# Optimization experiments

Hardware: AMD Instinct MI355X
Metric: run time of the kernel (lower is better)

The kernel has to match this reference:

```python
"""Interleaved hybrid decoder trunk: four pre-norm residual layers; layer i uses token mixer (i mod 4) and every layer ends with a gated ConvFFN.
Mixers: 0 multi-scale causal pooling (PoolFormer), 1 diagonal complex SSM (S5), 2 RG-LRU recurrent block (Hawk/Griffin), 3 stick-breaking attention with QK-norm.
Input x: (BATCH, SEQ, D_MODEL) float32. Output: (BATCH, SEQ, D_MODEL).
"""
import math
import jax, jax.numpy as jnp
from jax import lax

D_MODEL = 1024
BATCH = 16
SEQ = 2048
DEPTH = 4

N_MIXERS = 4
EPS = 1e-6
POOL_WINDOWS = (2, 4, 8, 16)
POOL_GROUP = D_MODEL // len(POOL_WINDOWS)
S5_GROUP = 16
S5_GROUPS = D_MODEL // S5_GROUP
S5_STATE = 64
S5_DT_MIN = 1e-3
S5_DT_MAX = 1e-1
LRU_WIDTH = D_MODEL
LRU_BLOCKS = 4
LRU_BLOCK = LRU_WIDTH // LRU_BLOCKS
LRU_CONV = 4
LRU_C = 8.0
SB_HEADS = 16
SB_HEAD_DIM = D_MODEL // SB_HEADS
SB_Q_BLOCK = 128
FFN_HIDDEN = 2816
FFN_CONV = 3


def n_layers_of(m):
    return len(range(m, DEPTH, N_MIXERS))


def rms_norm(x, g):
    xf = x.astype(jnp.float32)
    y = xf * lax.rsqrt(jnp.mean(xf * xf, axis=-1, keepdims=True) + EPS)
    return (y * g.astype(jnp.float32)).astype(x.dtype)


def causal_depthwise_conv(x, w, b):
    k_width = w.shape[0]
    seq = x.shape[1]
    xp = jnp.pad(x, ((0, 0), (k_width - 1, 0), (0, 0)))
    y = b
    for k in range(k_width):
        y = y + w[k] * xp[:, k:k + seq]
    return y


def linear_scan_combine(left, right):
    a_l, b_l = left
    a_r, b_r = right
    return a_r * a_l, a_r * b_l + b_r


def pool_mixer(x, w, b, scale):
    bsz, seq, _ = x.shape
    xf = x.astype(jnp.float32)
    cs = jnp.pad(jnp.cumsum(xf, axis=1), ((0, 0), (1, 0), (0, 0)))
    pos = jnp.arange(seq)
    groups = []
    for gi, w_len in enumerate(POOL_WINDOWS):
        c = cs[..., gi * POOL_GROUP:(gi + 1) * POOL_GROUP]
        lo = jnp.maximum(pos + 1 - w_len, 0)
        window_sum = c[:, 1:] - jnp.take(c, lo, axis=1)
        count = (pos + 1 - lo).astype(jnp.float32)[:, None]
        groups.append(window_sum / count - xf[..., gi * POOL_GROUP:(gi + 1) * POOL_GROUP])
    d = jnp.stack(groups, axis=2)
    y = jnp.einsum('bsgc,gcd->bsgd', d, w.astype(jnp.float32)).reshape(bsz, seq, D_MODEL) + b
    return (scale * y).astype(x.dtype)


def s5_mixer(x, lam_re, lam_im, log_dt, b_re, b_im, c_re, c_im, d_skip, w_out, b_out):
    f32 = jnp.float32
    bsz, seq, _ = x.shape
    xf = x.astype(f32)
    u = xf.reshape(bsz, seq, S5_GROUPS, S5_GROUP)
    lam = lax.complex(jnp.minimum(lam_re.astype(f32), -1e-4), lam_im.astype(f32))
    dt = jnp.exp(log_dt.astype(f32))[:, None]
    lam_bar = jnp.exp(lam * dt)
    b_bar = ((lam_bar - 1.0) / lam)[..., None] * lax.complex(b_re.astype(f32), b_im.astype(f32))
    bu = lax.complex(jnp.einsum('bsgh,gph->bsgp', u, jnp.real(b_bar)),
                     jnp.einsum('bsgh,gph->bsgp', u, jnp.imag(b_bar)))
    a = jnp.broadcast_to(lam_bar, (seq,) + lam_bar.shape)[None]
    _, states = lax.associative_scan(linear_scan_combine, (a, bu), axis=1)
    y = (jnp.einsum('bsgp,ghp->bsgh', jnp.real(states), c_re.astype(f32))
         - jnp.einsum('bsgp,ghp->bsgh', jnp.imag(states), c_im.astype(f32)))
    y = y.reshape(bsz, seq, D_MODEL) + d_skip.astype(f32) * xf
    y = jax.nn.gelu(y).astype(x.dtype)
    val, gate = jnp.split(y @ w_out + b_out, 2, axis=-1)
    return val * jax.nn.sigmoid(gate)


def rglru_mixer(x, w_in, conv_w, conv_b, w_a, b_a, w_x, b_x, lam, w_out):
    f32 = jnp.float32
    bsz, seq, _ = x.shape
    gate_branch, rec = jnp.split(x @ w_in, 2, axis=-1)
    rec = causal_depthwise_conv(rec, conv_w, conv_b).astype(f32)
    rb = rec.reshape(bsz, seq, LRU_BLOCKS, LRU_BLOCK)
    r = jax.nn.sigmoid(jnp.einsum('bsnc,ncd->bsnd', rb, w_a.astype(f32)).reshape(bsz, seq, LRU_WIDTH) + b_a)
    i = jax.nn.sigmoid(jnp.einsum('bsnc,ncd->bsnd', rb, w_x.astype(f32)).reshape(bsz, seq, LRU_WIDTH) + b_x)
    log_a = -LRU_C * r * jax.nn.softplus(-lam.astype(f32))
    a = jnp.exp(log_a)
    mult = jnp.sqrt(-jnp.expm1(2.0 * log_a))
    _, h = lax.associative_scan(linear_scan_combine, (a, mult * (i * rec)), axis=1)
    y = jax.nn.gelu(gate_branch.astype(f32)) * h
    return y.astype(x.dtype) @ w_out


def stick_breaking_mixer(x, w_qkv, q_g, k_g, w_o):
    bsz, seq, _ = x.shape
    q, k, v = jnp.split(x @ w_qkv, 3, axis=-1)
    to_heads = lambda t: t.reshape(bsz, seq, SB_HEADS, SB_HEAD_DIM).transpose(0, 2, 1, 3)
    q = rms_norm(to_heads(q), q_g)
    k = rms_norm(to_heads(k), k_g)
    v = to_heads(v)
    scale = 1.0 / math.sqrt(SB_HEAD_DIM)
    outs = []
    for start in range(0, seq, SB_Q_BLOCK):
        end = start + SB_Q_BLOCK
        kb, vb = k[:, :, :end], v[:, :, :end]
        z = jnp.einsum('bhtd,bhsd->bhts', q[:, :, start:end], kb).astype(jnp.float32) * scale
        t_pos = start + jnp.arange(SB_Q_BLOCK)[:, None]
        s_pos = jnp.arange(end)[None, :]
        mask = s_pos < t_pos
        log_1m_beta = jnp.where(mask, jax.nn.log_sigmoid(-z), 0.0)
        rest = lax.cumsum(log_1m_beta, axis=3, reverse=True) - log_1m_beta
        att = jnp.where(mask, jnp.exp(jax.nn.log_sigmoid(z) + rest), 0.0)
        outs.append(jnp.einsum('bhts,bhsd->bhtd', att.astype(v.dtype), vb))
    o = jnp.concatenate(outs, axis=2).transpose(0, 2, 1, 3).reshape(bsz, seq, D_MODEL)
    return o @ w_o


def conv_ffn(x, w_in, conv_w, conv_b, w_out):
    h = causal_depthwise_conv(x @ w_in, conv_w, conv_b)
    val, gate = jnp.split(h, 2, axis=-1)
    return (jax.nn.silu(gate) * val) @ w_out


def setup_inputs(seed: int = 0) -> dict:
    key = jax.random.key(seed)
    ks = iter(jax.random.split(key, 40))
    nrm = lambda shape, std: jax.random.normal(next(ks), shape, jnp.float32) * std
    gain = lambda shape: 1.0 + nrm(shape, 0.02)
    nA, nB, nC, nD = (n_layers_of(m) for m in range(N_MIXERS))
    G, P, H = S5_GROUPS, S5_STATE, S5_GROUP
    a0 = jax.random.uniform(next(ks), (nC, LRU_WIDTH), jnp.float32, 0.9, 0.999)
    return {
        "x": nrm((BATCH, SEQ, D_MODEL), 1.0),
        "norm_mix_g": gain((DEPTH, D_MODEL)),
        "norm_ffn_g": gain((DEPTH, D_MODEL)),
        "pool_w": nrm((nA, len(POOL_WINDOWS), POOL_GROUP, POOL_GROUP), POOL_GROUP ** -0.5),
        "pool_b": nrm((nA, D_MODEL), 0.01),
        "pool_scale": 1.0 + nrm((nA, D_MODEL), 0.1),
        "s5_lam_re": -0.5 + nrm((nA * 0 + nB, G, P), 0.01),
        "s5_lam_im": math.pi * jnp.arange(P, dtype=jnp.float32) + nrm((nB, G, P), 0.01),
        "s5_log_dt": jax.random.uniform(next(ks), (nB, G), jnp.float32, math.log(S5_DT_MIN), math.log(S5_DT_MAX)),
        "s5_b_re": nrm((nB, G, P, H), (2 * H) ** -0.5),
        "s5_b_im": nrm((nB, G, P, H), (2 * H) ** -0.5),
        "s5_c_re": nrm((nB, G, H, P), P ** -0.5),
        "s5_c_im": nrm((nB, G, H, P), P ** -0.5),
        "s5_d": nrm((nB, D_MODEL), 1.0),
        "s5_w_out": nrm((nB, D_MODEL, 2 * D_MODEL), D_MODEL ** -0.5),
        "s5_b_out": nrm((nB, 2 * D_MODEL), 0.01),
        "lru_w_in": nrm((nC, D_MODEL, 2 * LRU_WIDTH), D_MODEL ** -0.5),
        "lru_conv_w": nrm((nC, LRU_CONV, LRU_WIDTH), LRU_CONV ** -0.5),
        "lru_conv_b": nrm((nC, LRU_WIDTH), 0.01),
        "lru_w_a": nrm((nC, LRU_BLOCKS, LRU_BLOCK, LRU_BLOCK), LRU_BLOCK ** -0.5),
        "lru_b_a": nrm((nC, LRU_WIDTH), 0.01),
        "lru_w_x": nrm((nC, LRU_BLOCKS, LRU_BLOCK, LRU_BLOCK), LRU_BLOCK ** -0.5),
        "lru_b_x": nrm((nC, LRU_WIDTH), 0.01),
        "lru_lam": jnp.log(a0) - jnp.log1p(-a0),
        "lru_w_out": nrm((nC, LRU_WIDTH, D_MODEL), LRU_WIDTH ** -0.5),
        "sb_w_qkv": nrm((nD, D_MODEL, 3 * D_MODEL), D_MODEL ** -0.5),
        "sb_q_g": gain((nD, SB_HEAD_DIM)),
        "sb_k_g": gain((nD, SB_HEAD_DIM)),
        "sb_w_o": nrm((nD, D_MODEL, D_MODEL), D_MODEL ** -0.5),
        "ffn_w_in": nrm((DEPTH, D_MODEL, 2 * FFN_HIDDEN), D_MODEL ** -0.5),
        "ffn_conv_w": nrm((DEPTH, FFN_CONV, 2 * FFN_HIDDEN), FFN_CONV ** -0.5),
        "ffn_conv_b": nrm((DEPTH, 2 * FFN_HIDDEN), 0.01),
        "ffn_w_out": nrm((DEPTH, FFN_HIDDEN, D_MODEL), FFN_HIDDEN ** -0.5),
    }


def reference(x, norm_mix_g, norm_ffn_g,
              pool_w, pool_b, pool_scale,
              s5_lam_re, s5_lam_im, s5_log_dt, s5_b_re, s5_b_im, s5_c_re, s5_c_im, s5_d, s5_w_out, s5_b_out,
              lru_w_in, lru_conv_w, lru_conv_b, lru_w_a, lru_b_a, lru_w_x, lru_b_x, lru_lam, lru_w_out,
              sb_w_qkv, sb_q_g, sb_k_g, sb_w_o,
              ffn_w_in, ffn_conv_w, ffn_conv_b, ffn_w_out):
    for layer in range(DEPTH):
        m, j = layer % N_MIXERS, layer // N_MIXERS
        h = rms_norm(x, norm_mix_g[layer])
        if m == 0:
            y = pool_mixer(h, pool_w[j], pool_b[j], pool_scale[j])
        elif m == 1:
            y = s5_mixer(h, s5_lam_re[j], s5_lam_im[j], s5_log_dt[j], s5_b_re[j], s5_b_im[j],
                         s5_c_re[j], s5_c_im[j], s5_d[j], s5_w_out[j], s5_b_out[j])
        elif m == 2:
            y = rglru_mixer(h, lru_w_in[j], lru_conv_w[j], lru_conv_b[j], lru_w_a[j], lru_b_a[j],
                            lru_w_x[j], lru_b_x[j], lru_lam[j], lru_w_out[j])
        else:
            y = stick_breaking_mixer(h, sb_w_qkv[j], sb_q_g[j], sb_k_g[j], sb_w_o[j])
        x = x + y.astype(x.dtype)
        f = conv_ffn(rms_norm(x, norm_ffn_g[layer]), ffn_w_in[layer], ffn_conv_w[layer], ffn_conv_b[layer], ffn_w_out[layer])
        x = x + f.astype(x.dtype)
    return x
```

## Files before the change

### kernel.hip

```cpp
#include <hip/hip_runtime.h>
#include <hip/hip_cooperative_groups.h>
#include <cstdio>
#include <cstring>
namespace cg = cooperative_groups;

#define LAS __attribute__((address_space(3)))
typedef unsigned short bf16_t;
typedef short bf16x8 __attribute__((ext_vector_type(8)));
typedef short bf16x4 __attribute__((ext_vector_type(4)));
typedef float f32x4 __attribute__((ext_vector_type(4)));
typedef float f32x16 __attribute__((ext_vector_type(16)));
typedef unsigned u32x4 __attribute__((ext_vector_type(4)));
typedef unsigned u32x2 __attribute__((ext_vector_type(2)));

constexpr int T = 32768, D = 1024, SEQ = 2048, FH = 2816, F2 = 5632;
constexpr int NTHREADS = 512;
constexpr int LDS_BYTES = 147456;
constexpr int XCH_OFF = 131072, MISC_OFF = 131072 + 8192;
constexpr size_t MiB = 1u << 20;
constexpr size_t WS_WPOOL = 1 * MiB, WS_WS5 = 2 * MiB, WS_WLIN = 6 * MiB, WS_WGATE = 10 * MiB, WS_WLOUT = 11 * MiB,
                 WS_WQKV = 13 * MiB, WS_WWO = 19 * MiB, WS_WF1 = 21 * MiB, WS_WF2 = 65 * MiB,
                 WS_HN = 96 * MiB, WS_BIG = 160 * MiB, WS_RAW = 480 * MiB, WS_END = 492 * MiB;
constexpr size_t ACT = 64 * MiB;

typedef __bf16 bf16v2_t __attribute__((ext_vector_type(2)));
__device__ __forceinline__ unsigned cvt_pk_bf16(float lo, float hi) { const bf16v2_t v = {(__bf16)lo, (__bf16)hi}; return __builtin_bit_cast(unsigned, v); }
__device__ __forceinline__ float bf2f(unsigned short b) { return __uint_as_float(((unsigned)b) << 16); }
__device__ __forceinline__ float bflo(unsigned w) { return __uint_as_float(w << 16); }
__device__ __forceinline__ float bfhi(unsigned w) { return __uint_as_float(w & 0xffff0000u); }
__device__ __forceinline__ float sigmoidf_(float x) { return __builtin_amdgcn_rcpf(1.0f + __expf(-x)); }
__device__ __forceinline__ float gelu_tanh(float x) { const float k = 1.5957691216f * (x + 0.044715f * x * x * x); return x * __builtin_amdgcn_rcpf(1.0f + __expf(-k)); }
__device__ __forceinline__ float wave_sum(float v) {
#pragma unroll
    for (int o = 1; o < 64; o <<= 1) v += __shfl_xor(v, o);
    return v;
}
__device__ __forceinline__ int otid() { int t = threadIdx.x; asm volatile("" : "+v"(t)); return t; }
template <int CTRL> __device__ __forceinline__ float dpp_upd(float old, float src) {
    return __int_as_float(__builtin_amdgcn_update_dpp(__float_as_int(old), __float_as_int(src), CTRL, 0xf, 0xf, false));
}
template <int CTRL> __device__ __forceinline__ float dpp0(float src) { return __int_as_float(__builtin_amdgcn_update_dpp(0, __float_as_int(src), CTRL, 0xf, 0xf, true)); }
__device__ __forceinline__ void conv_taps(float& h, float cur, float prev, float w1, float w0, float w1m, float w0m) {
    asm("s_nop 1\n\t"
        "v_fmac_f32_dpp %0, %1, %3 row_shr:1 row_mask:0xf bank_mask:0xf bound_ctrl:1\n\t"
        "v_fmac_f32_dpp %0, %1, %4 row_shr:2 row_mask:0xf bank_mask:0xf bound_ctrl:1\n\t"
        "v_fmac_f32_dpp %0, %2, %5 row_ror:1 row_mask:0xf bank_mask:0xf\n\t"
        "v_fmac_f32_dpp %0, %2, %6 row_ror:2 row_mask:0xf bank_mask:0xf"
        : "+v"(h) : "v"(cur), "v"(prev), "v"(w1), "v"(w0), "v"(w1m), "v"(w0m));
}
__device__ __forceinline__ float prev1(float prev, float cur) { const float t = dpp_upd<0x121>(0.f, prev); return dpp_upd<0x111>(t, cur); }
__device__ __forceinline__ float prev2(float prev, float cur) { const float t = dpp_upd<0x122>(0.f, prev); return dpp_upd<0x112>(t, cur); }

namespace pg8 {
constexpr int BM = 256, BK = 64, HALF = 128, HTB = HALF * BK * 2, STAGE_BYTES = 8 * HTB, NXCD = 8, WGM = 8;
__host__ __device__ __forceinline__ int lds_byte(int r, int c) { const int st = (r >> 4) * 2 + (c >> 5), rr = r & 15, cc = c & 31, ob = rr * 64 + cc * 2; return st * 1024 + (ob ^ (((ob >> 9) & 1) << 5)); }
__host__ __device__ __forceinline__ void stage_rc(int b, int& R, int& C) { const int st = b / 1024, sb = b % 1024, swz = sb ^ (((sb >> 9) & 1) << 5); R = (st >> 1) * 16 + swz / 64; C = (st & 1) * 32 + (swz % 64) / 2; }
__host__ __device__ __forceinline__ int perm32(int rho) { const int n = rho >> 4, i = rho & 15; return 8 * (i >> 2) + 4 * n + (i & 3); }
struct Unit { int pm, pn; };
struct Gemm { const bf16_t* A; const bf16_t* Bt; int M, N, K, lda, ldb, a_shift, a_step; };
struct StaticOrder {
    int nM, nN, nwg, G, c;
    __device__ __forceinline__ void init(int M, int N, int G_, int c_) { nM = M / BM; nN = N / BM; nwg = nM * nN; G = G_; c = c_; }
    __device__ __forceinline__ bool next(int i, Unit& u) const {
        const long L = (long)i * G + c; if (L >= nwg) return false;
        int wgid = (int)L; { const int q = nwg / NXCD, r = nwg % NXCD, xcd = wgid % NXCD, off = wgid / NXCD; wgid = (xcd < r ? xcd * (q + 1) : r * (q + 1) + (xcd - r) * q) + off; }
        const int nig = WGM * nN, gid = wgid / nig, fm = gid * WGM, gsz = (nM - fm) < WGM ? (nM - fm) : WGM;
        u.pm = fm + ((wgid % nig) % gsz); u.pn = (wgid % nig) / gsz; return true;
    }
};
template <class Epi>
__device__ __forceinline__ void gemm_phase(LAS unsigned char* lds, const Gemm g, const StaticOrder& S, const Epi& E) {
    int tid_ = threadIdx.x; asm volatile("" : "+v"(tid_));
    const int tid = tid_, wid = __builtin_amdgcn_readfirstlane(tid >> 6), lane = tid & 63, wr = wid >> 2, wc = wid & 3, fr = lane & 15, fq = lane >> 4;
    const int K = g.K, nt = K / BK;
    unsigned voffA[2], voffB[2];
#pragma unroll
    for (int i = 0; i < 2; ++i) { int R, C; stage_rc(tid * 16 + i * 8192, R, C); const int Rb = Epi::PERM ? ((R & ~31) + perm32(R & 31)) : R;
        voffA[i] = (unsigned)(R * g.lda + C) * 2u; voffB[i] = (unsigned)(Rb * g.ldb + C) * 2u; }
    const size_t kstep = (size_t)(BK * 2);
    const size_t hstepA = (size_t)HALF * g.lda * 2, hstepB = (size_t)HALF * g.ldb * 2;
    const size_t tstepA = 2 * hstepA, tstepB = 2 * hstepB;
    const unsigned ldsw = (unsigned)wid * 1024u;
    const int aoff = lds_byte(wr * 64 + fr, fq * 8), boff = lds_byte(wc * 32 + fr, fq * 8);
#define PG8_SA(b, h) (((b) * 2 + (h)) * HTB)
#define PG8_SB(b, h) ((4 + (b) * 2 + (h)) * HTB)
#define PG8_STAGE(bufoff, gbase, voff) do { _Pragma("unroll") for (int _i = 0; _i < 2; ++_i) \
        __builtin_amdgcn_global_load_lds((const unsigned*)((const char*)(gbase) + (voff)[_i]), (LAS unsigned*)(lds + (bufoff) + ldsw + _i * 8192), 16, 0, 0); } while (0)
#define PG8_LDA(dst, b, h) do { _Pragma("unroll") for (int m = 0; m < 4; ++m) _Pragma("unroll") for (int k = 0; k < 2; ++k) dst[m][k] = *(const LAS bf16x8*)(lds + PG8_SA(b, h) + aoff + m * 2048 + k * 1024); } while (0)
#define PG8_LDB(dst, b, h) do { _Pragma("unroll") for (int n = 0; n < 2; ++n) _Pragma("unroll") for (int k = 0; k < 2; ++k) dst[n][k] = *(const LAS bf16x8*)(lds + PG8_SB(b, h) + boff + n * 2048 + k * 1024); } while (0)
#define PG8_MMA(ai, bj, At, Bt) do { __builtin_amdgcn_s_setprio(1); _Pragma("unroll") for (int m = 0; m < 4; ++m) _Pragma("unroll") for (int n = 0; n < 2; ++n) _Pragma("unroll") for (int k = 0; k < 2; ++k) \
        acc[ai][bj][m][n] = __builtin_amdgcn_mfma_f32_16x16x32_bf16(Bt[n][k], At[m][k], acc[ai][bj][m][n], 0, 0, 0); __builtin_amdgcn_s_setprio(0); } while (0)
#define PG8_WAIT_V(n) asm volatile("s_waitcnt vmcnt(" #n ")" ::: "memory")
#define PG8_WAIT_L(n) asm volatile("s_waitcnt lgkmcnt(" #n ")" ::: "memory")
#define PG8_BAR __builtin_amdgcn_s_barrier()
#define PG8_SCHED __builtin_amdgcn_sched_barrier(0)
    Unit cur, nxt; int ui = 0;
    if (!S.next(0, cur)) return;
    f32x4 acc[2][2][4][2];
#pragma unroll
    for (int a = 0; a < 2; ++a)
#pragma unroll
        for (int b = 0; b < 2; ++b)
#pragma unroll
            for (int m = 0; m < 4; ++m)
#pragma unroll
                for (int n = 0; n < 2; ++n) acc[a][b][m][n] = (f32x4){0.f, 0.f, 0.f, 0.f};
    bf16x8 At[4][2], B0[2][2], B1[2][2];
    const char* cA = (const char*)g.A + (size_t)cur.pm * tstepA + (size_t)(cur.pn >> g.a_shift) * g.a_step; const char* cB = (const char*)g.Bt + (size_t)cur.pn * tstepB;
    PG8_STAGE(PG8_SB(0, 0), cB, voffB); PG8_STAGE(PG8_SA(0, 0), cA, voffA); PG8_STAGE(PG8_SB(0, 1), cB + hstepB, voffB); PG8_STAGE(PG8_SA(0, 1), cA + hstepA, voffA);
    if (wr == 1) PG8_BAR;
    PG8_WAIT_V(4); PG8_BAR;
    PG8_STAGE(PG8_SB(1, 0), cB + kstep, voffB); PG8_STAGE(PG8_SA(1, 0), cA + kstep, voffA); PG8_STAGE(PG8_SB(1, 1), cB + hstepB + kstep, voffB);
    PG8_WAIT_V(6); PG8_BAR;
    for (;;) {
        const bool has_next = S.next(ui + 1, nxt);
        const char* nA = has_next ? (const char*)g.A + (size_t)nxt.pm * tstepA + (size_t)(nxt.pn >> g.a_shift) * g.a_step : cA; const char* nB = has_next ? (const char*)g.Bt + (size_t)nxt.pn * tstepB : cB;
        for (int t = 0; t < nt; t += 2) {
            const bool last = (t == nt - 2);
            const char* a1 = cA + (size_t)(t + 1) * kstep;
            const char* a2 = last ? nA : cA + (size_t)(t + 2) * kstep; const char* b2 = last ? nB : cB + (size_t)(t + 2) * kstep;
            const char* a3 = a2 + kstep; const char* b3 = b2 + kstep;
            PG8_LDB(B0, 0, 0); PG8_SCHED; PG8_LDA(At, 0, 0); PG8_STAGE(PG8_SA(1, 1), a1 + hstepA, voffA);
            PG8_WAIT_L(8); PG8_BAR; PG8_WAIT_L(0); PG8_MMA(0, 0, At, B0); PG8_BAR; PG8_SCHED;
            PG8_LDB(B1, 0, 1); PG8_STAGE(PG8_SB(0, 0), b2, voffB);
            PG8_BAR; PG8_WAIT_L(0); PG8_MMA(0, 1, At, B1); PG8_BAR;
            PG8_LDA(At, 0, 1); PG8_STAGE(PG8_SA(0, 0), a2, voffA);
            PG8_BAR; PG8_WAIT_L(0); PG8_MMA(1, 0, At, B0); PG8_BAR; PG8_SCHED;
            PG8_STAGE(PG8_SB(0, 1), b2 + hstepB, voffB);
            PG8_WAIT_V(6); PG8_BAR; PG8_MMA(1, 1, At, B1); PG8_BAR;
            PG8_LDB(B0, 1, 0); PG8_SCHED; PG8_LDA(At, 1, 0); PG8_STAGE(PG8_SA(0, 1), a2 + hstepA, voffA);
            PG8_WAIT_L(8); PG8_BAR; PG8_WAIT_L(0); PG8_MMA(0, 0, At, B0); PG8_BAR; PG8_SCHED;
            PG8_LDB(B1, 1, 1); PG8_STAGE(PG8_SB(1, 0), b3, voffB);
            PG8_BAR; PG8_WAIT_L(0); PG8_MMA(0, 1, At, B1); PG8_BAR;
            PG8_LDA(At, 1, 1); PG8_STAGE(PG8_SA(1, 0), a3, voffA);
            PG8_BAR; PG8_WAIT_L(0); PG8_MMA(1, 0, At, B0); PG8_BAR; PG8_SCHED;
            PG8_STAGE(PG8_SB(1, 1), b3 + hstepB, voffB);
            PG8_WAIT_V(6); PG8_BAR; PG8_MMA(1, 1, At, B1); PG8_BAR;
        }
        E(acc, cur, wr, wc, fr, fq);
        if (!has_next) break;
#pragma unroll
        for (int a = 0; a < 2; ++a)
#pragma unroll
            for (int b = 0; b < 2; ++b)
#pragma unroll
                for (int m = 0; m < 4; ++m)
#pragma unroll
                    for (int n = 0; n < 2; ++n) acc[a][b][m][n] = (f32x4){0.f, 0.f, 0.f, 0.f};
        cur = nxt; cA = nA; cB = nB; ++ui;
    }
    PG8_WAIT_V(0);
    if (wr == 0) PG8_BAR;
    PG8_BAR;
#undef PG8_SA
#undef PG8_SB
#undef PG8_STAGE
#undef PG8_LDA
#undef PG8_LDB
#undef PG8_MMA
#undef PG8_WAIT_V
#undef PG8_WAIT_L
#undef PG8_BAR
#undef PG8_SCHED
}
}
using pg8::Unit;
typedef const f32x4 (&AccRef)[2][2][4][2];

struct EpiRes {
    static constexpr bool PERM = false;
    const float* base; float* out; const float* scale; const float* bias;
    __device__ __forceinline__ void operator()(AccRef acc, const Unit& u, int wr, int wc, int fr, int fq) const {
        const int row0 = u.pm * 256 + wr * 64 + fr, col0 = u.pn * 256 + wc * 32 + 4 * fq;
        f32x4 sv[2][2], bv[2][2];
#pragma unroll
        for (int bj = 0; bj < 2; ++bj)
#pragma unroll
            for (int n = 0; n < 2; ++n) {
                sv[bj][n] = scale ? *(const f32x4*)(scale + col0 + bj * 128 + n * 16) : (f32x4){1.f, 1.f, 1.f, 1.f};
                bv[bj][n] = bias ? *(const f32x4*)(bias + col0 + bj * 128 + n * 16) : (f32x4){0.f, 0.f, 0.f, 0.f}; }
#pragma unroll
// ... 123 lines not shown
};
struct EpiFfn1 {
    static constexpr bool PERM = true;
    bf16_t* Aout; const float* cw; const float* cb; float* raw; LAS float* xch;
    __device__ __forceinline__ void operator()(AccRef acc, const Unit& u, int wr, int wc, int fr, int fq) const {
        const int clb = 32 * wc + 8 * fq;
        f32x4 cwv[2][8];
        { const float* cv = cw + 128 * u.pn + clb; const float* cg = cv + FH; const float* bp = cb + 128 * u.pn + clb;
          cwv[0][0] = *(const f32x4*)(cv); cwv[0][1] = *(const f32x4*)(cv + F2); cwv[0][2] = *(const f32x4*)(cv + 2 * F2); cwv[0][3] = *(const f32x4*)(bp);
          cwv[0][4] = *(const f32x4*)(cg); cwv[0][5] = *(const f32x4*)(cg + F2); cwv[0][6] = *(const f32x4*)(cg + 2 * F2); cwv[0][7] = *(const f32x4*)(bp + FH); }
        if (fr >= 14) {
#pragma unroll
            for (int ai = 0; ai < 2; ++ai)
#pragma unroll
                for (int bj = 0; bj < 2; ++bj)
#pragma unroll
                    for (int n = 0; n < 2; ++n) *(LAS f32x4*)(xch + ((ai * 2 + wr) * 2 + (fr - 14)) * 256 + bj * 128 + clb + 4 * n) = acc[ai][bj][3][n];
        }
        float* rawu = raw + (size_t)(u.pm * 22 + u.pn) * 1024;
        if (wr == 0 && fr < 2) {
#pragma unroll
            for (int bj = 0; bj < 2; ++bj)
#pragma unroll
                for (int n = 0; n < 2; ++n) *(f32x4*)(rawu + fr * 256 + bj * 128 + clb + 4 * n) = acc[0][bj][0][n];
        }
        if (wr == 1 && fr >= 14) {
#pragma unroll
            for (int bj = 0; bj < 2; ++bj)
#pragma unroll
                for (int n = 0; n < 2; ++n) *(f32x4*)(rawu + (fr - 12) * 256 + bj * 128 + clb + 4 * n) = acc[1][bj][3][n];
        }
        asm volatile("s_waitcnt lgkmcnt(0)" ::: "memory"); __builtin_amdgcn_s_barrier(); __builtin_amdgcn_s_barrier(); asm volatile("" ::: "memory");
        const int hc0 = 128 * u.pn + clb, row0 = u.pm * 256 + wr * 64 + fr;
        const float m1 = fr == 0 ? 1.f : 0.f, m2 = fr < 2 ? 1.f : 0.f;
#pragma unroll
        for (int n = 0; n < 2; ++n) {
            const f32x4 w0v = cwv[n][0], w1v = cwv[n][1], w2v = cwv[n][2], bvv = cwv[n][3], w0g = cwv[n][4], w1g = cwv[n][5], w2g = cwv[n][6], bvg = cwv[n][7];
            const f32x4 w0vm = w0v * m2, w1vm = w1v * m1, w0gm = w0g * m2, w1gm = w1g * m1;
#pragma unroll
            for (int ai = 0; ai < 2; ++ai) {
                if (n == 0 && ai == 1) {
                    asm volatile("" ::: "memory");
                    const float* cv = cw + hc0 + 4; const float* cg = cv + FH; const float* bp = cb + hc0 + 4;
                    cwv[1][0] = *(const f32x4*)(cv); cwv[1][1] = *(const f32x4*)(cv + F2); cwv[1][2] = *(const f32x4*)(cv + 2 * F2); cwv[1][3] = *(const f32x4*)(bp);
                    cwv[1][4] = *(const f32x4*)(cg); cwv[1][5] = *(const f32x4*)(cg + F2); cwv[1][6] = *(const f32x4*)(cg + 2 * F2); cwv[1][7] = *(const f32x4*)(bp + FH);
                    asm volatile("" ::: "memory"); }
                f32x4 hv = (f32x4){0.f, 0.f, 0.f, 0.f}, hg = hv;
                const int pb = ai * 2 + wr - 1;
                if (pb >= 0 && fr >= 14) { hv = *(const LAS f32x4*)(xch + (pb * 2 + (fr - 14)) * 256 + clb + 4 * n); hg = *(const LAS f32x4*)(xch + (pb * 2 + (fr - 14)) * 256 + 128 + clb + 4 * n); }
#pragma unroll
                for (int m = 0; m < 4; ++m) {
                    const f32x4 pv = m ? acc[ai][0][m ? m - 1 : 0][n] : hv, pg = m ? acc[ai][1][m ? m - 1 : 0][n] : hg;
                    const f32x4 cvv = acc[ai][0][m][n], cgg = acc[ai][1][m][n];
                    float o[4];
#pragma unroll
                    for (int j = 0; j < 4; ++j) {
                        float hval = bvv[j] + w2v[j] * cvv[j];
                        conv_taps(hval, cvv[j], pv[j], w1v[j], w0v[j], w1vm[j], w0vm[j]);
                        float hgat = bvg[j] + w2g[j] * cgg[j];
                        conv_taps(hgat, cgg[j], pg[j], w1g[j], w0g[j], w1gm[j], w0gm[j]);
                        o[j] = hgat * sigmoidf_(hgat) * hval; }
                    u32x2 w; w.x = cvt_pk_bf16(o[0], o[1]); w.y = cvt_pk_bf16(o[2], o[3]);
                    *(u32x2*)(Aout + (size_t)(row0 + ai * 128 + m * 16) * FH + hc0 + 4 * n) = w; } } }
    }
};

#define XB_TMO      128
#define XB_XCNT(j)  (256  + 64 * (j))
#define XB_XSUB(j)  (1280 + 64 * (j))
#define XB_XGEN(j)  (2304 + 64 * (j))
#define XB_TOP      3328
#define XB_TOPGEN   3392
#define XCD_BAR_WORDS 3456
#define XB_SPIN_CAP (1u << 24)
__device__ __forceinline__ unsigned xb_ld(unsigned* p)              { return __hip_atomic_load(p, __ATOMIC_RELAXED, __HIP_MEMORY_SCOPE_AGENT); }
__device__ __forceinline__ unsigned xb_add(unsigned* p, unsigned v) { return __hip_atomic_fetch_add(p, v, __ATOMIC_RELAXED, __HIP_MEMORY_SCOPE_AGENT); }
__device__ __forceinline__ unsigned xb_xcc_id() { return (unsigned)__builtin_amdgcn_s_getreg((3 << 11) | 20) & 0xFu; }
#define XB_SPIN(cond, bar) do { unsigned _sp = 0; while (cond) { __builtin_amdgcn_s_sleep(1); \
    if ((++_sp & 255u) == 0u) { if (xb_ld(&(bar)[XB_TMO])) break; if (_sp > XB_SPIN_CAP) { atomicAdd(&(bar)[XB_TMO], 1u); break; } } } } while (0)
struct XcdBarrier { unsigned* bar; unsigned x; volatile LAS unsigned* st; };
__device__ __forceinline__ XcdBarrier xcd_barrier_post(unsigned* bar, volatile LAS unsigned* st) {
    XcdBarrier b; b.bar = bar; b.x = xb_xcc_id(); b.st = st;
    if (threadIdx.x == 0) (void)xb_add(&bar[XB_XCNT(b.x)], 1u);
    return b;
}
__device__ __forceinline__ void xcd_barrier_complete(unsigned* bar, unsigned x, unsigned& nloc, unsigned& nx) {
    const unsigned G = gridDim.x * gridDim.y * gridDim.z;
    unsigned sum, cnt, mine, sp = 0u;
    for (;;) {
        sum = 0u; cnt = 0u; mine = 0u;
#pragma unroll
        for (unsigned j = 0; j < 16; ++j) { const unsigned c = xb_ld(&bar[XB_XCNT(j)]); sum += c; cnt += (c > 0u) ? 1u : 0u; mine = (j == x) ? c : mine; }
        if (sum == G) break;
// ... 154 lines not shown
        for (int i = 0; i < 32; ++i) { float la[8], bb[8]; ld8(LA + base + (size_t)i * D, la); ld8(BV + base + (size_t)i * D, bb);
#pragma unroll
            for (int q = 0; q < 8; ++q) { Bv[q] = __expf(la[q]) * Bv[q] + bb[q]; sl[q] += la[q]; } }
#pragma unroll
        for (int q = 0; q < 8; ++q) { sA[tc * 64 + c8 * 8 + q] = __expf(sl[q]); sB[tc * 64 + c8 * 8 + q] = Bv[q]; }
        __syncthreads();
        for (int j = 0; j < tc; ++j) {
            const f32x4 a0 = *(const LAS f32x4*)(sA + j * 64 + c8 * 8), a1 = *(const LAS f32x4*)(sA + j * 64 + c8 * 8 + 4), b0 = *(const LAS f32x4*)(sB + j * 64 + c8 * 8), b1 = *(const LAS f32x4*)(sB + j * 64 + c8 * 8 + 4);
#pragma unroll
            for (int q = 0; q < 4; ++q) { h[q] = a0[q] * h[q] + b0[q]; h[4 + q] = a1[q] * h[4 + q] + b1[q]; } }
#pragma unroll 4
        for (int i = 0; i < 32; ++i) { float la[8], bb[8], gg[8], y[8]; ld8(LA + base + (size_t)i * D, la); ld8(BV + base + (size_t)i * D, bb); ld8(GG + base + (size_t)i * D, gg);
#pragma unroll
            for (int q = 0; q < 8; ++q) { h[q] = __expf(la[q]) * h[q] + bb[q]; y[q] = gg[q] * h[q]; }
            st8(GG + base + (size_t)i * D, y); }
        __syncthreads();
    }
}
__device__ __forceinline__ void ffn_fix_panel(const float* raw, const float* cw, const float* cb, bf16_t* Aout, int pm) {
    if ((pm & 7) == 0) return;
    for (int idx = otid(); idx < 2 * FH; idx += NTHREADS) {
        const int hc = idx % FH, rr = idx / FH;
        const int pn = hc >> 7, cl = hc & 127;
        const float* cur = raw + (size_t)(pm * 22 + pn) * 1024; const float* prv = raw + (size_t)((pm - 1) * 22 + pn) * 1024;
        float hh[2];
#pragma unroll
        for (int part = 0; part < 2; ++part) { const int off = part * 128 + cl, col = part * FH + hc;
            const float x0 = cur[rr * 256 + off], x1 = rr ? cur[off] : prv[3 * 256 + off], x2 = rr ? prv[3 * 256 + off] : prv[2 * 256 + off];
            hh[part] = cb[col] + cw[2 * F2 + col] * x0 + cw[F2 + col] * x1 + cw[col] * x2; }
        const float o = hh[1] * sigmoidf_(hh[1]) * hh[0];
        Aout[(size_t)(pm * 256 + rr) * FH + hc] = (bf16_t)(cvt_pk_bf16(o, 0.f) & 0xffffu);
    }
}
__device__ __forceinline__ void vt_phase(const bf16_t* V, bf16_t* VT, LAS unsigned char* lds) {
    const int tid__ = otid(); const int lane = tid__ & 63, wave = tid__ >> 6;
    LAS bf16_t* scr = (LAS bf16_t*)(lds + wave * 8704);
    const int gw = blockIdx.x * 8 + wave, ngw = gridDim.x * 8;
    for (int it = gw; it < 16 * 16 * 32; it += ngw) {
        const int st = it & 31, h = (it >> 5) & 15, b = it >> 9, s0 = st * 64;
#pragma unroll
        for (int j = 0; j < 8; ++j) { const int i = (lane >> 3) + 8 * j, c = lane & 7;
            const u32x4 w = *(const u32x4*)(V + (size_t)(b * SEQ + s0 + i) * D + h * 64 + 8 * c);
            *(LAS u32x2*)(scr + i * 68 + 8 * c) = (u32x2){w.x, w.y}; *(LAS u32x2*)(scr + i * 68 + 8 * c + 4) = (u32x2){w.z, w.w}; }
        asm volatile("s_waitcnt lgkmcnt(0)" ::: "memory");
#pragma unroll
        for (int j = 0; j < 8; ++j) { const int d = (lane >> 3) + 8 * j, c = lane & 7;
            unsigned short e[8];
#pragma unroll
            for (int k = 0; k < 8; ++k) e[k] = scr[(8 * c + k) * 68 + d];
            u32x4 w; w.x = e[0] | ((unsigned)e[1] << 16); w.y = e[2] | ((unsigned)e[3] << 16); w.z = e[4] | ((unsigned)e[5] << 16); w.w = e[6] | ((unsigned)e[7] << 16);
            *(u32x4*)(VT + ((size_t)(b * 16 + h) * 64 + d) * SEQ + s0 + 8 * c) = w; }
        asm volatile("s_waitcnt lgkmcnt(0)" ::: "memory");
    }
}

__device__ __forceinline__ void s5_phase(const Params& P, const bf16_t* hn, bf16_t* ys, LAS unsigned char* lds) {
    const int tid__ = otid(); const int lane = tid__ & 63, wave = tid__ >> 6;
    if (wave >= 4) return;
    LAS unsigned* S = (LAS unsigned*)(lds + wave * 8704);
    const float* lam_re = P.in[6]; const float* lam_im = P.in[7]; const float* log_dt = P.in[8]; const float* b_re = P.in[9]; const float* b_im = P.in[10];
    const float* c_re = P.in[11]; const float* c_im = P.in[12]; const float* dsk = P.in[13];
    const int c32 = lane & 31, hf = lane >> 5, c16 = lane & 15, q4 = lane >> 4;
    for (int unit = blockIdx.x * 4 + wave; unit < 1024; unit += gridDim.x * 4) {
        const int b = unit >> 6, g = unit & 63;
        const float dt = expf(log_dt[g]);
        float ar, ai;
        { const float lr = fminf(lam_re[g * 64 + lane], -1e-4f), li = lam_im[g * 64 + lane]; const float er = expf(lr * dt); ar = er * cosf(li * dt); ai = er * sinf(li * dt); }
        bf16x8 Bre[2], Bim[2];
#pragma unroll
        for (int pb = 0; pb < 2; ++pb) {
            const int pp = pb * 32 + c32;
            const float lr = fminf(lam_re[g * 64 + pp], -1e-4f), li = lam_im[g * 64 + pp]; const float er = expf(lr * dt);
            const float nr = er * cosf(li * dt) - 1.0f, ni = er * sinf(li * dt), dd = lr * lr + li * li;
            const float cr = (nr * lr + ni * li) / dd, ci = (ni * lr - nr * li) / dd;
            const float* br = b_re + (size_t)(g * 64 + pp) * 16 + 8 * hf; const float* bi = b_im + (size_t)(g * 64 + pp) * 16 + 8 * hf;
            unsigned wr_[4], wi_[4];
#pragma unroll
            for (int i = 0; i < 4; ++i) { const float r0 = br[2 * i], i0 = bi[2 * i], r1 = br[2 * i + 1], i1 = bi[2 * i + 1];
                wr_[i] = cvt_pk_bf16(cr * r0 - ci * i0, cr * r1 - ci * i1); wi_[i] = cvt_pk_bf16(cr * i0 + ci * r0, cr * i1 + ci * r1); }
            Bre[pb] = __builtin_bit_cast(bf16x8, (u32x4){wr_[0], wr_[1], wr_[2], wr_[3]}); Bim[pb] = __builtin_bit_cast(bf16x8, (u32x4){wi_[0], wi_[1], wi_[2], wi_[3]});
        }
        bf16x8 Cf[4];
#pragma unroll
        for (int kb = 0; kb < 4; ++kb) { const int p0 = kb * 16 + 4 * q4; const float* cr = c_re + (size_t)(g * 16 + c16) * 64 + p0; const float* ci = c_im + (size_t)(g * 16 + c16) * 64 + p0;
            Cf[kb] = __builtin_bit_cast(bf16x8, (u32x4){cvt_pk_bf16(cr[0], -ci[0]), cvt_pk_bf16(cr[1], -ci[1]), cvt_pk_bf16(cr[2], -ci[2]), cvt_pk_bf16(cr[3], -ci[3])}); }
        float dk[4];
#pragma unroll
        for (int r = 0; r < 4; ++r) dk[r] = dsk[g * 16 + 4 * q4 + r];
// ... 12 lines not shown
              for (int tb = 0; tb < 2; ++tb) uwn[tb] = *(const u32x2*)(hb + (size_t)(tn + tb * 16 + c16) * D + 4 * q4); }
            const f32x16 z16 = {0.f, 0.f, 0.f, 0.f, 0.f, 0.f, 0.f, 0.f, 0.f, 0.f, 0.f, 0.f, 0.f, 0.f, 0.f, 0.f};
            f32x16 r0 = __builtin_amdgcn_mfma_f32_32x32x16_bf16(uf, Bre[0], z16, 0, 0, 0), r1 = __builtin_amdgcn_mfma_f32_32x32x16_bf16(uf, Bre[1], z16, 0, 0, 0);
            f32x16 i0 = __builtin_amdgcn_mfma_f32_32x32x16_bf16(uf, Bim[0], z16, 0, 0, 0), i1 = __builtin_amdgcn_mfma_f32_32x32x16_bf16(uf, Bim[1], z16, 0, 0, 0);
#pragma unroll
            for (int q = 0; q < 4; ++q) {
                float xr[8], xi[8];
#pragma unroll
                for (int i = 0; i < 4; ++i) {
                    auto pr = __builtin_amdgcn_permlane32_swap(__float_as_uint(r0[4 * q + i]), __float_as_uint(r1[4 * q + i]), false, false);
                    auto pi = __builtin_amdgcn_permlane32_swap(__float_as_uint(i0[4 * q + i]), __float_as_uint(i1[4 * q + i]), false, false);
                    xr[i] = __uint_as_float(pr[0]); xr[4 + i] = __uint_as_float(pr[1]); xi[i] = __uint_as_float(pi[0]); xi[4 + i] = __uint_as_float(pi[1]); }
#pragma unroll
                for (int i = 0; i < 8; ++i) { const float nr = ar * sr - ai * si + xr[i], ni = ar * si + ai * sr + xi[i]; sr = nr; si = ni;
                    S[(8 * q + i) * 68 + lane] = cvt_pk_bf16(sr, si); }
            }
            asm volatile("" ::: "memory");
#pragma unroll
            for (int tb = 0; tb < 2; ++tb) {
                f32x4 y = (f32x4){0.f, 0.f, 0.f, 0.f};
#pragma unroll
                for (int kb = 0; kb < 4; ++kb) { const bf16x8 sf = __builtin_bit_cast(bf16x8, *(const LAS u32x4*)(S + (tb * 16 + c16) * 68 + kb * 16 + 4 * q4));
                    y = __builtin_amdgcn_mfma_f32_16x16x32_bf16(Cf[kb], sf, y, 0, 0, 0); }
                const size_t off = (size_t)(t0 + tb * 16 + c16) * D + 4 * q4;
                const u32x2 uw = uwc[tb];
                const float u0 = bflo(uw.x), u1 = bfhi(uw.x), u2 = bflo(uw.y), u3 = bfhi(uw.y);
                u32x2 w; w.x = cvt_pk_bf16(gelu_tanh(y[0] + dk[0] * u0), gelu_tanh(y[1] + dk[1] * u1)); w.y = cvt_pk_bf16(gelu_tanh(y[2] + dk[2] * u2), gelu_tanh(y[3] + dk[3] * u3));
                *(u32x2*)(yb + off) = w;
            }
        }
    }
}

__device__ __forceinline__ void attn_phase(const bf16_t* Q, const bf16_t* Kb, const bf16_t* VT, bf16_t* O) {
    const int tid__ = otid(); const int lane = tid__ & 63, wave = tid__ >> 6, c32 = lane & 31, hf = lane >> 5;
    for (int bh = blockIdx.x; bh < 256; bh += gridDim.x) {
        const int b = bh >> 4, h = bh & 15;
        const bf16_t* vtb = VT + (size_t)(b * 16 + h) * 64 * SEQ;
        for (int it = 0; it < 8; ++it) {
            const int qb = wave * 8 + it, t0 = qb * 32;
            const bf16_t* qp = Q + (size_t)(b * SEQ + t0 + c32) * D + h * 64 + 8 * hf;
            bf16x8 qf[4];
#pragma unroll
            for (int kd = 0; kd < 4; ++kd) qf[kd] = *(const bf16x8*)(qp + 16 * kd);
            f32x16 o0 = {0.f, 0.f, 0.f, 0.f, 0.f, 0.f, 0.f, 0.f, 0.f, 0.f, 0.f, 0.f, 0.f, 0.f, 0.f, 0.f}, o1 = o0;
            float R = 0.f;
            bf16x8 kfn[4];
            { const bf16_t* kp = Kb + (size_t)(b * SEQ + qb * 32 + c32) * D + h * 64 + 8 * hf;
#pragma unroll
              for (int kd = 0; kd < 4; ++kd) kfn[kd] = *(const bf16x8*)(kp + 16 * kd); }
            for (int kt = qb; kt >= 0; --kt) {
                const int s0 = kt * 32;
                f32x16 z = {0.f, 0.f, 0.f, 0.f, 0.f, 0.f, 0.f, 0.f, 0.f, 0.f, 0.f, 0.f, 0.f, 0.f, 0.f, 0.f};
#pragma unroll
                for (int kd = 0; kd < 4; ++kd) z = __builtin_amdgcn_mfma_f32_32x32x16_bf16(kfn[kd], qf[kd], z, 0, 0, 0);
                { const int sn = kt > 0 ? s0 - 32 : s0;
                  const bf16_t* kp = Kb + (size_t)(b * SEQ + sn + c32) * D + h * 64 + 8 * hf;
#pragma unroll
                  for (int kd = 0; kd < 4; ++kd) kfn[kd] = *(const bf16x8*)(kp + 16 * kd); }
                bf16x8 vf[2][2];
#pragma unroll
                for (int db = 0; db < 2; ++db)
#pragma unroll
                    for (int ks = 0; ks < 2; ++ks) { const bf16_t* vp = vtb + (size_t)(db * 32 + c32) * SEQ + s0 + 16 * ks + 4 * hf;
                        const u32x2 a = *(const u32x2*)vp, c = *(const u32x2*)(vp + 8); vf[db][ks] = __builtin_bit_cast(bf16x8, (u32x4){a.x, a.y, c.x, c.y}); }
                float L[16], lg[16];
                const bool diag = (kt == qb);
#pragma unroll
                for (int r = 0; r < 16; ++r) { const float zz = z[r]; const float sp = fmaxf(zz, 0.f) + __logf(1.0f + __expf(-fabsf(zz)));
                    const int sl = 8 * (r >> 2) + 4 * hf + (r & 3); const bool valid = !diag || (sl < c32);
                    L[r] = valid ? -sp : 0.f; lg[r] = valid ? zz - sp : -1e30f; }
// ... 64 lines not shown
    { pg8::Gemm g{B0, (const bf16_t*)(ws + WS_WPOOL), T, 1024, 256, D, 256, 0, 512}; S.init(T, 1024, G, bx);
      EpiRes E{P.in[0], X, P.in[5], P.in[4]}; pg8::gemm_phase(lds, g, S, E); }
    SYNC();
    FFN_BLOCK(0, true);
    rmsnorm_phase(X, P.in[1] + 1 * D, HN);
    SYNC();
    s5_phase(P, HN, B0, lds);
    SYNC();
    { pg8::Gemm g{B0, (const bf16_t*)(ws + WS_WS5), T, 2048, 1024, D, D, 0, 0}; S.init(T, 2048, G, bx);
      EpiGateRes E{X, P.in[15]}; pg8::gemm_phase(lds, g, S, E); }
    SYNC();
    FFN_BLOCK(1, true);
    rmsnorm_phase(X, P.in[1] + 2 * D, HN);
    SYNC();
    { pg8::Gemm g{HN, (const bf16_t*)(ws + WS_WLIN), T, 2048, 1024, D, D, 0, 0}; S.init(T, 2048, G, bx);
      EpiLruIn E{B0, B1}; pg8::gemm_phase(lds, g, S, E); }
    SYNC();
    lruconv_phase(B1, P.in[17], P.in[18], B2);
    SYNC();
    { pg8::Gemm g{B2, (const bf16_t*)(ws + WS_WGATE), T, 2048, 256, D, 256, 1, 512}; S.init(T, 2048, G, bx);
      EpiGates E{B2, B3, B4, P.in[20], P.in[22], P.in[23]}; pg8::gemm_phase(lds, g, S, E); }
    SYNC();
    lruscan_phase(B3, B4, B0, lds);
    SYNC();
    { pg8::Gemm g{B0, (const bf16_t*)(ws + WS_WLOUT), T, 1024, 1024, D, D, 0, 0}; S.init(T, 1024, G, bx);
      EpiRes E{X, X, nullptr, nullptr}; pg8::gemm_phase(lds, g, S, E); }
    SYNC();
    FFN_BLOCK(2, true);
    rmsnorm_phase(X, P.in[1] + 3 * D, HN);
    SYNC();
    { pg8::Gemm g{HN, (const bf16_t*)(ws + WS_WQKV), T, 3072, 1024, D, D, 0, 0}; S.init(T, 3072, G, bx);
      EpiQKV E{B0, P.in[26], P.in[27]}; pg8::gemm_phase(lds, g, S, E); }
    SYNC();
    vt_phase(B2, B3, lds);
    SYNC();
    attn_phase(B0, B1, B3, B4);
    SYNC();
    { pg8::Gemm g{B4, (const bf16_t*)(ws + WS_WWO), T, 1024, 1024, D, D, 0, 0}; S.init(T, 1024, G, bx);
      EpiRes E{X, X, nullptr, nullptr}; pg8::gemm_phase(lds, g, S, E); }
    SYNC();
    FFN_BLOCK(3, false);
}

extern "C" void kernel_launch(void* const* d_in, const int* in_sizes, int n_in, void* d_out, int out_size, void* d_ws, size_t ws_size, hipStream_t stream) {
    static int grid = 0;
    if (grid == 0) {
        if (n_in != 33 || out_size != T * D || ws_size < WS_END) { fprintf(stderr, "kernel_launch: unexpected shapes (n_in %d out %d ws %zu)\n", n_in, out_size, ws_size); grid = -1; return; }
        int dev = 0, cus = 0, per_cu = 0;
        (void)hipGetDevice(&dev); (void)hipDeviceGetAttribute(&cus, hipDeviceAttributeMultiprocessorCount, dev);
        if (hipFuncSetAttribute((const void*)fwd_megakernel, hipFuncAttributeMaxDynamicSharedMemorySize, LDS_BYTES) != hipSuccess) { fprintf(stderr, "kernel_launch: hipFuncSetAttribute failed\n"); grid = -1; return; }
        (void)hipOccupancyMaxActiveBlocksPerMultiprocessor(&per_cu, (const void*)fwd_megakernel, NTHREADS, LDS_BYTES);
        (void)hipGetLastError();
        if (per_cu < 1) per_cu = 1;
        grid = cus * per_cu;
        if (grid > 256) grid = 256;
    }
    if (grid < 0) return;
    Params p; memset(&p, 0, sizeof(p));
    for (int i = 0; i < 33; ++i) p.in[i] = (const float*)d_in[i];
    p.out = (float*)d_out; p.ws = (unsigned char*)d_ws;
    unsigned char* ws = (unsigned char*)d_ws;
    int nj = 0, items = 0;
    auto add = [&](const float* src, bf16_t* dst, int K, int ld, int nrows, int map, int hh) {
        Job& j = p.jobs[nj++]; j.src = src; j.dst = dst; j.K = K; j.ld = ld; j.nrows = nrows; j.map = map; j.hh = hh; j.item0 = items; items += (K / 64) * (nrows / 32); };
    for (int l = 0; l < 4; ++l) add(p.in[29] + (size_t)l * D * F2, (bf16_t*)(ws + WS_WF1) + (size_t)l * F2 * D, 1024, F2, F2, 1, FH);
    for (int l = 0; l < 4; ++l) add(p.in[32] + (size_t)l * FH * D, (bf16_t*)(ws + WS_WF2) + (size_t)l * D * FH, FH, D, D, 0, 0);
    for (int gI = 0; gI < 4; ++gI) add(p.in[3] + (size_t)gI * 65536, (bf16_t*)(ws + WS_WPOOL) + (size_t)gI * 65536, 256, 256, 256, 0, 0);
    add(p.in[14], (bf16_t*)(ws + WS_WS5), 1024, 2048, 2048, 1, 1024);
    add(p.in[16], (bf16_t*)(ws + WS_WLIN), 1024, 2048, 2048, 0, 0);
// ... 12 lines not shown
```

Baseline: 4.165 ms.

## Fuse V transpose into attention phase and simplify FFN conv DPP taps

The standalone V-transpose phase and its grid-wide sync are removed. Each attention block now transposes its own (batch, head) V slice into the VT buffer through LDS, then does a block-level barrier before the attention loop. The FFN causal-conv taps use row_shl with bound_ctrl in place of masked row_ror, which drops the precomputed masked-weight multiplies. The early prefetch of conv weights also moves to the first iteration. The fused transpose is serialized per block ahead of attention instead of spread across all waves of the grid, and the DPP neighbour semantics change at row boundaries, which risks correctness.

```diff
diff --git a/kernel.hip b/kernel.hip
--- a/kernel.hip
+++ b/kernel.hip
@@ -40,13 +40,13 @@
     return __int_as_float(__builtin_amdgcn_update_dpp(__float_as_int(old), __float_as_int(src), CTRL, 0xf, 0xf, false));
 }
 template <int CTRL> __device__ __forceinline__ float dpp0(float src) { return __int_as_float(__builtin_amdgcn_update_dpp(0, __float_as_int(src), CTRL, 0xf, 0xf, true)); }
-__device__ __forceinline__ void conv_taps(float& h, float cur, float prev, float w1, float w0, float w1m, float w0m) {
+__device__ __forceinline__ void conv_taps(float& h, float cur, float prev, float w1, float w0) {
     asm("s_nop 1\n\t"
         "v_fmac_f32_dpp %0, %1, %3 row_shr:1 row_mask:0xf bank_mask:0xf bound_ctrl:1\n\t"
         "v_fmac_f32_dpp %0, %1, %4 row_shr:2 row_mask:0xf bank_mask:0xf bound_ctrl:1\n\t"
-        "v_fmac_f32_dpp %0, %2, %5 row_ror:1 row_mask:0xf bank_mask:0xf\n\t"
-        "v_fmac_f32_dpp %0, %2, %6 row_ror:2 row_mask:0xf bank_mask:0xf"
-        : "+v"(h) : "v"(cur), "v"(prev), "v"(w1), "v"(w0), "v"(w1m), "v"(w0m));
+        "v_fmac_f32_dpp %0, %2, %3 row_shl:15 row_mask:0xf bank_mask:0xf bound_ctrl:1\n\t"
+        "v_fmac_f32_dpp %0, %2, %4 row_shl:14 row_mask:0xf bank_mask:0xf bound_ctrl:1"
+        : "+v"(h) : "v"(cur), "v"(prev), "v"(w1), "v"(w0));
 }
 __device__ __forceinline__ float prev1(float prev, float cur) { const float t = dpp_upd<0x121>(0.f, prev); return dpp_upd<0x111>(t, cur); }
 __device__ __forceinline__ float prev2(float prev, float cur) { const float t = dpp_upd<0x122>(0.f, prev); return dpp_upd<0x112>(t, cur); }
@@ -97,6 +97,7 @@
     Unit cur, nxt; int ui = 0;
     if (!S.next(0, cur)) return;
     f32x4 acc[2][2][4][2];
+    {
 #pragma unroll
     for (int a = 0; a < 2; ++a)
 #pragma unroll
@@ -105,6 +106,7 @@
             for (int m = 0; m < 4; ++m)
 #pragma unroll
                 for (int n = 0; n < 2; ++n) acc[a][b][m][n] = (f32x4){0.f, 0.f, 0.f, 0.f};
+    }
     bf16x8 At[4][2], B0[2][2], B1[2][2];
     const char* cA = (const char*)g.A + (size_t)cur.pm * tstepA + (size_t)(cur.pn >> g.a_shift) * g.a_step; const char* cB = (const char*)g.Bt + (size_t)cur.pn * tstepB;
     PG8_STAGE(PG8_SB(0, 0), cB, voffB); PG8_STAGE(PG8_SA(0, 0), cA, voffA); PG8_STAGE(PG8_SB(0, 1), cB + hstepB, voffB); PG8_STAGE(PG8_SA(0, 1), cA + hstepA, voffA);
@@ -139,6 +141,7 @@
         }
         E(acc, cur, wr, wc, fr, fq);
         if (!has_next) break;
+        {
 #pragma unroll
         for (int a = 0; a < 2; ++a)
 #pragma unroll
@@ -147,6 +150,7 @@
                 for (int m = 0; m < 4; ++m)
 #pragma unroll
                     for (int n = 0; n < 2; ++n) acc[a][b][m][n] = (f32x4){0.f, 0.f, 0.f, 0.f};
+        }
         cur = nxt; cA = nA; cB = nB; ++ui;
     }
     PG8_WAIT_V(0);
@@ -336,14 +340,12 @@
         }
         asm volatile("s_waitcnt lgkmcnt(0)" ::: "memory"); __builtin_amdgcn_s_barrier(); __builtin_amdgcn_s_barrier(); asm volatile("" ::: "memory");
         const int hc0 = 128 * u.pn + clb, row0 = u.pm * 256 + wr * 64 + fr;
-        const float m1 = fr == 0 ? 1.f : 0.f, m2 = fr < 2 ? 1.f : 0.f;
 #pragma unroll
         for (int n = 0; n < 2; ++n) {
             const f32x4 w0v = cwv[n][0], w1v = cwv[n][1], w2v = cwv[n][2], bvv = cwv[n][3], w0g = cwv[n][4], w1g = cwv[n][5], w2g = cwv[n][6], bvg = cwv[n][7];
-            const f32x4 w0vm = w0v * m2, w1vm = w1v * m1, w0gm = w0g * m2, w1gm = w1g * m1;
 #pragma unroll
             for (int ai = 0; ai < 2; ++ai) {
-                if (n == 0 && ai == 1) {
+                if (n == 0 && ai == 0) {
                     asm volatile("" ::: "memory");
                     const float* cv = cw + hc0 + 4; const float* cg = cv + FH; const float* bp = cb + hc0 + 4;
                     cwv[1][0] = *(const f32x4*)(cv); cwv[1][1] = *(const f32x4*)(cv + F2); cwv[1][2] = *(const f32x4*)(cv + 2 * F2); cwv[1][3] = *(const f32x4*)(bp);
@@ -360,9 +362,9 @@
 #pragma unroll
                     for (int j = 0; j < 4; ++j) {
                         float hval = bvv[j] + w2v[j] * cvv[j];
-                        conv_taps(hval, cvv[j], pv[j], w1v[j], w0v[j], w1vm[j], w0vm[j]);
+                        conv_taps(hval, cvv[j], pv[j], w1v[j], w0v[j]);
                         float hgat = bvg[j] + w2g[j] * cgg[j];
-                        conv_taps(hgat, cgg[j], pg[j], w1g[j], w0g[j], w1gm[j], w0gm[j]);
+                        conv_taps(hgat, cgg[j], pg[j], w1g[j], w0g[j]);
                         o[j] = hgat * sigmoidf_(hgat) * hval; }
                     u32x2 w; w.x = cvt_pk_bf16(o[0], o[1]); w.y = cvt_pk_bf16(o[2], o[3]);
                     *(u32x2*)(Aout + (size_t)(row0 + ai * 128 + m * 16) * FH + hc0 + 4 * n) = w; } } }
@@ -583,28 +585,6 @@
         Aout[(size_t)(pm * 256 + rr) * FH + hc] = (bf16_t)(cvt_pk_bf16(o, 0.f) & 0xffffu);
     }
 }
-__device__ __forceinline__ void vt_phase(const bf16_t* V, bf16_t* VT, LAS unsigned char* lds) {
-    const int tid__ = otid(); const int lane = tid__ & 63, wave = tid__ >> 6;
-    LAS bf16_t* scr = (LAS bf16_t*)(lds + wave * 8704);
-    const int gw = blockIdx.x * 8 + wave, ngw = gridDim.x * 8;
-    for (int it = gw; it < 16 * 16 * 32; it += ngw) {
-        const int st = it & 31, h = (it >> 5) & 15, b = it >> 9, s0 = st * 64;
-#pragma unroll
-        for (int j = 0; j < 8; ++j) { const int i = (lane >> 3) + 8 * j, c = lane & 7;
-            const u32x4 w = *(const u32x4*)(V + (size_t)(b * SEQ + s0 + i) * D + h * 64 + 8 * c);
-            *(LAS u32x2*)(scr + i * 68 + 8 * c) = (u32x2){w.x, w.y}; *(LAS u32x2*)(scr + i * 68 + 8 * c + 4) = (u32x2){w.z, w.w}; }
-        asm volatile("s_waitcnt lgkmcnt(0)" ::: "memory");
-#pragma unroll
-        for (int j = 0; j < 8; ++j) { const int d = (lane >> 3) + 8 * j, c = lane & 7;
-            unsigned short e[8];
-#pragma unroll
-            for (int k = 0; k < 8; ++k) e[k] = scr[(8 * c + k) * 68 + d];
-            u32x4 w; w.x = e[0] | ((unsigned)e[1] << 16); w.y = e[2] | ((unsigned)e[3] << 16); w.z = e[4] | ((unsigned)e[5] << 16); w.w = e[6] | ((unsigned)e[7] << 16);
-            *(u32x4*)(VT + ((size_t)(b * 16 + h) * 64 + d) * SEQ + s0 + 8 * c) = w; }
-        asm volatile("s_waitcnt lgkmcnt(0)" ::: "memory");
-    }
-}
-
 __device__ __forceinline__ void s5_phase(const Params& P, const bf16_t* hn, bf16_t* ys, LAS unsigned char* lds) {
     const int tid__ = otid(); const int lane = tid__ & 63, wave = tid__ >> 6;
     if (wave >= 4) return;
@@ -683,11 +663,32 @@
     }
 }
 
-__device__ __forceinline__ void attn_phase(const bf16_t* Q, const bf16_t* Kb, const bf16_t* VT, bf16_t* O) {
+__device__ __forceinline__ void attn_phase(const bf16_t* Q, const bf16_t* Kb, const bf16_t* V, bf16_t* VT, bf16_t* O, LAS unsigned char* lds) {
     const int tid__ = otid(); const int lane = tid__ & 63, wave = tid__ >> 6, c32 = lane & 31, hf = lane >> 5;
     for (int bh = blockIdx.x; bh < 256; bh += gridDim.x) {
         const int b = bh >> 4, h = bh & 15;
-        const bf16_t* vtb = VT + (size_t)(b * 16 + h) * 64 * SEQ;
+        bf16_t* vtw = VT + (size_t)(b * 16 + h) * 64 * SEQ;
+        {
+            LAS bf16_t* scr = (LAS bf16_t*)(lds + wave * 8704);
+            for (int st = wave * 4; st < wave * 4 + 4; ++st) {
+                const int s0 = st * 64;
+#pragma unroll
+                for (int j = 0; j < 8; ++j) { const int i = (lane >> 3) + 8 * j, c = lane & 7;
+                    const u32x4 w = *(const u32x4*)(V + (size_t)(b * SEQ + s0 + i) * D + h * 64 + 8 * c);
+                    *(LAS u32x2*)(scr + i * 68 + 8 * c) = (u32x2){w.x, w.y}; *(LAS u32x2*)(scr + i * 68 + 8 * c + 4) = (u32x2){w.z, w.w}; }
+                asm volatile("s_waitcnt lgkmcnt(0)" ::: "memory");
+#pragma unroll
+                for (int j = 0; j < 8; ++j) { const int d = (lane >> 3) + 8 * j, c = lane & 7;
+                    unsigned short e[8];
+#pragma unroll
+                    for (int k = 0; k < 8; ++k) e[k] = scr[(8 * c + k) * 68 + d];
+                    u32x4 w; w.x = e[0] | ((unsigned)e[1] << 16); w.y = e[2] | ((unsigned)e[3] << 16); w.z = e[4] | ((unsigned)e[5] << 16); w.w = e[6] | ((unsigned)e[7] << 16);
+                    *(u32x4*)(vtw + (size_t)d * SEQ + s0 + 8 * c) = w; }
+                asm volatile("s_waitcnt lgkmcnt(0)" ::: "memory");
+            }
+            asm volatile("s_waitcnt vmcnt(0)" ::: "memory"); __syncthreads();
+        }
+        const bf16_t* vtb = vtw;
         for (int it = 0; it < 8; ++it) {
             const int qb = wave * 8 + it, t0 = qb * 32;
             const bf16_t* qp = Q + (size_t)(b * SEQ + t0 + c32) * D + h * 64 + 8 * hf;
@@ -818,9 +819,7 @@
     { pg8::Gemm g{HN, (const bf16_t*)(ws + WS_WQKV), T, 3072, 1024, D, D, 0, 0}; S.init(T, 3072, G, bx);
       EpiQKV E{B0, P.in[26], P.in[27]}; pg8::gemm_phase(lds, g, S, E); }
     SYNC();
-    vt_phase(B2, B3, lds);
-    SYNC();
-    attn_phase(B0, B1, B3, B4);
+    attn_phase(B0, B1, B2, B3, B4, lds);
     SYNC();
     { pg8::Gemm g{B4, (const bf16_t*)(ws + WS_WWO), T, 1024, 1024, D, D, 0, 0}; S.init(T, 1024, G, bx);
       EpiRes E{X, X, nullptr, nullptr}; pg8::gemm_phase(lds, g, S, E); }
```

Result: no change. 4.160 ms (-0.1%).
